# Kernel tuning notes

Measured on AMD Instinct MI355X. Metric: run time of the kernel, lower is better.

The kernel has to match this reference:

```python
"""Hybrid streaming-encoder trunk of DEPTH layers.

Each layer (sandwich RMSNorm around both sub-layers):
  u = RMSNorm(h); one combined input projection u @ w_in whose columns are partitioned into
  head groups: stick-breaking attention (q,k,v), Conformer convolution module (GLU value, gate),
  Griffin RG-LRU block (recurrent branch, gelu gate branch). Each group output is RMS-normalised
  with its own gain, the groups are concatenated and passed through one output projection,
  post-normalised and added to the residual. Then a sandwich-normalised dense SwiGLU FFN.
All mixers are frame-causal (hence chunk-causal for CHUNK-frame chunks).

Inputs: x (BATCH, SEQ, D_MODEL) float32; per-layer parameters stacked on a leading DEPTH axis.
Output: (BATCH, SEQ, D_MODEL).
"""
import jax
import jax.numpy as jnp
from jax import lax

D_MODEL = 2048
BATCH = 4
SEQ = 2048
DEPTH = 4

Q_BLOCK = 128
ATTN_WIDTH = D_MODEL // 2
ATTN_HEAD_DIM = 128
ATTN_HEADS = ATTN_WIDTH // ATTN_HEAD_DIM
CONV_CH = D_MODEL // 4
DW_CONV_LEN = 31
LRU_WIDTH = D_MODEL // 4
LRU_BLOCKS = 4
LRU_BLOCK_DIM = LRU_WIDTH // LRU_BLOCKS
LRU_CONV_LEN = 4
LRU_C = 8.0
MIX_WIDTH = ATTN_WIDTH + CONV_CH + LRU_WIDTH
IN_COLS = 3 * ATTN_WIDTH + 2 * CONV_CH + 2 * LRU_WIDTH
SPLITS = [ATTN_WIDTH, 2 * ATTN_WIDTH, 3 * ATTN_WIDTH,
          3 * ATTN_WIDTH + CONV_CH, 3 * ATTN_WIDTH + 2 * CONV_CH,
          3 * ATTN_WIDTH + 2 * CONV_CH + LRU_WIDTH]
D_FF = -(-8 * D_MODEL // (3 * 256)) * 256
EPS = 1e-6


def rms_norm(x, g):
    xf = x.astype(jnp.float32)
    y = xf * lax.rsqrt(jnp.mean(xf * xf, axis=-1, keepdims=True) + EPS)
    return (y * g.astype(jnp.float32)).astype(x.dtype)


def layer_norm(x, g, b):
    xf = x.astype(jnp.float32)
    mu = jnp.mean(xf, axis=-1, keepdims=True)
    xc = xf - mu
    y = xc * lax.rsqrt(jnp.mean(xc * xc, axis=-1, keepdims=True) + EPS)
    return (y * g.astype(jnp.float32) + b.astype(jnp.float32)).astype(x.dtype)


def causal_depthwise_conv(x, w, b):
    width, ch = w.shape
    y = lax.conv_general_dilated(x, w[:, None, :].astype(x.dtype), window_strides=(1,),
                                 padding=[(width - 1, 0)],
                                 dimension_numbers=('NWC', 'WIO', 'NWC'),
                                 feature_group_count=ch)
    return y + b.astype(x.dtype)


def stick_breaking_attention(q, k, v):
    _, s_len, _, dh = q.shape
    scale = dh ** -0.5
    outs = []
    for blk in range(s_len // Q_BLOCK):
        q0 = blk * Q_BLOCK
        kv_len = q0 + Q_BLOCK
        qb = q[:, q0:kv_len].astype(jnp.float32)
        kb = k[:, :kv_len].astype(jnp.float32)
        vb = v[:, :kv_len].astype(jnp.float32)
        z = jnp.einsum('bqhd,bkhd->bhqk', qb, kb) * scale
        q_pos = q0 + jnp.arange(Q_BLOCK)
        k_pos = jnp.arange(kv_len)
        mask = k_pos[None, :] < q_pos[:, None]
        log_keep = jnp.where(mask, jax.nn.log_sigmoid(-z), 0.0)
        log_later = lax.cumsum(log_keep, axis=3, reverse=True) - log_keep
        log_w = jax.nn.log_sigmoid(z) + log_later
        w = jnp.where(mask, jnp.exp(log_w), 0.0)
        outs.append(jnp.einsum('bhqk,bkhd->bqhd', w, vb))
    return jnp.concatenate(outs, axis=1).astype(v.dtype)


def conformer_conv(c_val, c_gate, dw_w, dw_b, ln_g, ln_b):
    u = c_val * jax.nn.sigmoid(c_gate)
    u = causal_depthwise_conv(u, dw_w, dw_b)
    u = layer_norm(u, ln_g, ln_b)
    return jax.nn.silu(u)


def griffin_recurrent(r_x, r_y, conv_w, conv_b, w_a, b_a, w_i, b_i, lam):
    xr = causal_depthwise_conv(r_x, conv_w, conv_b)
    bsz, s_len, width = xr.shape
    xb = xr.reshape(bsz, s_len, LRU_BLOCKS, LRU_BLOCK_DIM)
    gate_a = jnp.einsum('bsni,nio->bsno', xb, w_a).reshape(bsz, s_len, width) + b_a
    gate_i = jnp.einsum('bsni,nio->bsno', xb, w_i).reshape(bsz, s_len, width) + b_i
    r = jax.nn.sigmoid(gate_a.astype(jnp.float32))
    i = jax.nn.sigmoid(gate_i.astype(jnp.float32))
    log_a = -LRU_C * r * jax.nn.softplus(-lam.astype(jnp.float32))
    a = jnp.exp(log_a)
    b = jnp.sqrt(-jnp.expm1(2.0 * log_a)) * (i * xr.astype(jnp.float32))

    def combine(left, right):
        a1, b1 = left
        a2, b2 = right
        return a1 * a2, a2 * b1 + b2

    _, h = lax.associative_scan(combine, (a, b), axis=1)
    return (h * jax.nn.gelu(r_y.astype(jnp.float32))).astype(r_x.dtype)


def setup_inputs(seed: int = 0) -> dict:
    key = jax.random.key(seed)
    ks = jax.random.split(key, 25)
    f32 = jnp.float32

    def nrm(k, shape, scale):
        return jax.random.normal(k, shape, f32) * scale

    def gain(k, shape):
        return 1.0 + 0.02 * jax.random.normal(k, shape, f32)

    u = jax.random.uniform(ks[20], (DEPTH, LRU_WIDTH), f32, 0.9, 0.999)
    a_base = u ** (1.0 / LRU_C)
    lam = jnp.log(a_base) - jnp.log1p(-a_base)
    return {
        'x': jax.random.normal(ks[0], (BATCH, SEQ, D_MODEL), f32),
        'w_in': nrm(ks[1], (DEPTH, D_MODEL, IN_COLS), D_MODEL ** -0.5),
        'w_out': nrm(ks[2], (DEPTH, MIX_WIDTH, D_MODEL), MIX_WIDTH ** -0.5),
        'g_pre_mix': gain(ks[3], (DEPTH, D_MODEL)),
        'g_post_mix': gain(ks[4], (DEPTH, D_MODEL)),
        'g_pre_ffn': gain(ks[5], (DEPTH, D_MODEL)),
        'g_post_ffn': gain(ks[6], (DEPTH, D_MODEL)),
        'g_attn_grp': gain(ks[7], (DEPTH, ATTN_WIDTH)),
        'g_conv_grp': gain(ks[8], (DEPTH, CONV_CH)),
        'g_lru_grp': gain(ks[9], (DEPTH, LRU_WIDTH)),
        'dw_conv_w': nrm(ks[10], (DEPTH, DW_CONV_LEN, CONV_CH), DW_CONV_LEN ** -0.5),
        'dw_conv_b': nrm(ks[11], (DEPTH, CONV_CH), 0.01),
        'conv_ln_g': gain(ks[12], (DEPTH, CONV_CH)),
        'conv_ln_b': nrm(ks[13], (DEPTH, CONV_CH), 0.01),
        'lru_conv_w': nrm(ks[14], (DEPTH, LRU_CONV_LEN, LRU_WIDTH), LRU_CONV_LEN ** -0.5),
        'lru_conv_b': nrm(ks[15], (DEPTH, LRU_WIDTH), 0.01),
        'lru_w_a': nrm(ks[16], (DEPTH, LRU_BLOCKS, LRU_BLOCK_DIM, LRU_BLOCK_DIM), LRU_BLOCK_DIM ** -0.5),
        'lru_b_a': nrm(ks[17], (DEPTH, LRU_WIDTH), 0.01),
        'lru_w_i': nrm(ks[18], (DEPTH, LRU_BLOCKS, LRU_BLOCK_DIM, LRU_BLOCK_DIM), LRU_BLOCK_DIM ** -0.5),
        'lru_b_i': nrm(ks[19], (DEPTH, LRU_WIDTH), 0.01),
        'lru_lambda': lam,
        'w_gate': nrm(ks[21], (DEPTH, D_MODEL, D_FF), D_MODEL ** -0.5),
        'w_up': nrm(ks[22], (DEPTH, D_MODEL, D_FF), D_MODEL ** -0.5),
        'w_down': nrm(ks[23], (DEPTH, D_FF, D_MODEL), D_FF ** -0.5),
    }


def reference(x, w_in, w_out, g_pre_mix, g_post_mix, g_pre_ffn, g_post_ffn,
              g_attn_grp, g_conv_grp, g_lru_grp, dw_conv_w, dw_conv_b, conv_ln_g, conv_ln_b,
              lru_conv_w, lru_conv_b, lru_w_a, lru_b_a, lru_w_i, lru_b_i, lru_lambda,
              w_gate, w_up, w_down):
    bsz, s_len, _ = x.shape
    heads = (bsz, s_len, ATTN_HEADS, ATTN_HEAD_DIM)
    h = x
    for l in range(DEPTH):
        u = rms_norm(h, g_pre_mix[l])
        proj = jnp.einsum('bsd,dc->bsc', u, w_in[l])
        q, k, v, c_val, c_gate, r_x, r_y = jnp.split(proj, SPLITS, axis=-1)
        y_attn = stick_breaking_attention(q.reshape(heads), k.reshape(heads),
                                          v.reshape(heads)).reshape(bsz, s_len, ATTN_WIDTH)
        y_conv = conformer_conv(c_val, c_gate, dw_conv_w[l], dw_conv_b[l],
                                conv_ln_g[l], conv_ln_b[l])
        y_lru = griffin_recurrent(r_x, r_y, lru_conv_w[l], lru_conv_b[l], lru_w_a[l], lru_b_a[l],
                                  lru_w_i[l], lru_b_i[l], lru_lambda[l])
        mixed = jnp.concatenate([rms_norm(y_attn, g_attn_grp[l]),
                                 rms_norm(y_conv, g_conv_grp[l]),
                                 rms_norm(y_lru, g_lru_grp[l])], axis=-1)
        h = h + rms_norm(jnp.einsum('bsc,cd->bsd', mixed, w_out[l]), g_post_mix[l])
        u = rms_norm(h, g_pre_ffn[l])
        f = jax.nn.silu(jnp.einsum('bsd,df->bsf', u, w_gate[l])) * jnp.einsum('bsd,df->bsf', u, w_up[l])
        h = h + rms_norm(jnp.einsum('bsf,fd->bsd', f, w_down[l]), g_post_ffn[l])
    return h
```

## Files before the change

kernel.hip:

```cpp
#include <hip/hip_runtime.h>
#include <hip/hip_cooperative_groups.h>
#include <cstdio>
#include <cstdint>
namespace cg = cooperative_groups;
namespace pg8 {
#define PG8_LAS __attribute__((address_space(3)))
typedef unsigned short bf16_t;
typedef short bf16x8 __attribute__((ext_vector_type(8)));
typedef float f32x4 __attribute__((ext_vector_type(4)));
typedef unsigned u32x4 __attribute__((ext_vector_type(4)));
constexpr int BM = 256, BK = 64, HALF = 128, HTB = HALF * BK * 2  , STAGE_BYTES = 8 * HTB, NXCD = 8, WGM = 8;

__host__ __device__ __forceinline__ int lds_byte(int r, int c) { const int st = (r >> 4) * 2 + (c >> 5), rr = r & 15, cc = c & 31, ob = rr * 64 + cc * 2; return st * 1024 + (ob ^ (((ob >> 9) & 1) << 5)); }
__host__ __device__ __forceinline__ void stage_rc(int b, int& R, int& C) { const int st = b / 1024, sb = b % 1024, swz = sb ^ (((sb >> 9) & 1) << 5); R = (st >> 1) * 16 + swz / 64; C = (st & 1) * 32 + (swz % 64) / 2; }
__host__ __device__ __forceinline__ int perm32(int rho) { const int n = rho >> 4, i = rho & 15; return 8 * (i >> 2) + 4 * n + (i & 3); }

struct Unit { int pm, pn; };
struct Gemm { const bf16_t* A; const bf16_t* Bt; int M, N, K; };

struct StaticOrder {
    int nM, nN, nwg, G, c;
    __host__ __device__ void init(int M, int N, int G_, int c_) { nM = M / BM; nN = N / BM; nwg = nM * nN; G = G_; c = c_; }
    __host__ __device__ bool next(int i, Unit& u) const {
        const long L = (long)i * G + c; if (L >= nwg) return false;
        int wgid = (int)L; { const int q = nwg / NXCD, r = nwg % NXCD, xcd = wgid % NXCD, off = wgid / NXCD; wgid = (xcd < r ? xcd * (q + 1) : r * (q + 1) + (xcd - r) * q) + off; }
        const int nig = WGM * nN, gid = wgid / nig, fm = gid * WGM, gsz = (nM - fm) < WGM ? (nM - fm) : WGM;
        u.pm = fm + ((wgid % nig) % gsz); u.pn = (wgid % nig) / gsz; return true;
    }
    __device__ __forceinline__ void a_ready(const Unit&) const {}
    __device__ __forceinline__ void done(const Unit&) const {}
};


__device__ __forceinline__ float fast_sigmoid(float x) { return __builtin_amdgcn_rcpf(1.0f + __expf(-x)); }
__device__ __forceinline__ unsigned cvt2(float lo, float hi) { typedef float f2_t __attribute__((ext_vector_type(2))); typedef __bf16 b2_t __attribute__((ext_vector_type(2))); f2_t v = {lo, hi}; b2_t b = __builtin_convertvector(v, b2_t); return __builtin_bit_cast(unsigned, b); }

template <int MODE, size_t OFF0, size_t OFF1, size_t OFF2> struct EpiWs {
    static constexpr bool PERM = (MODE != 3), AFTER_DRAIN = false;
    unsigned char* ws;
    __device__ __forceinline__ void operator()(const f32x4 (&acc)[2][2][4][2], const Unit& u, int wr, int wc, int fr, int fq) const {
        const int row0 = u.pm * BM + wr * 64 + fr;
        if constexpr (MODE == 3) {
            float* C = (float*)(ws + OFF0); constexpr int ldc = 2048; const int col0 = u.pn * BM + wc * 32 + 4 * fq;
#pragma unroll
            for (int ai = 0; ai < 2; ++ai)
#pragma unroll
                for (int m = 0; m < 4; ++m) { float* rowp = C + (size_t)(row0 + ai * HALF + m * 16) * ldc + col0;
#pragma unroll
                    for (int bj = 0; bj < 2; ++bj)
#pragma unroll
                        for (int n = 0; n < 2; ++n) *(f32x4*)(rowp + bj * HALF + n * 16) = acc[ai][bj][m][n]; }
        } else {
            const bool pair = (MODE == 2) || (MODE == 0 && u.pn >= 8 && u.pn < 12);
            if (pair) {
                constexpr int ld1 = (MODE == 2) ? 5632 : 512; constexpr int t1 = (MODE == 2) ? 0 : 8; constexpr bool swiglu = (MODE == 2);
                bf16_t* base = (bf16_t*)(ws + OFF1) + (size_t)row0 * ld1 + (u.pn - t1) * 128 + wc * 32 + 8 * fq;
#pragma unroll
                for (int ai = 0; ai < 2; ++ai)
#pragma unroll
                    for (int m = 0; m < 4; ++m) { bf16_t* rowp = base + (size_t)(ai * HALF + m * 16) * ld1;
                        float r[8];
#pragma unroll
                        for (int n = 0; n < 2; ++n)
#pragma unroll
                            for (int j = 0; j < 4; ++j) { const float x0 = acc[ai][0][m][n][j], x1 = acc[ai][1][m][n][j]; const float s = fast_sigmoid(x1); r[4 * n + j] = swiglu ? x0 * x1 * s : x0 * s; }
                        u32x4 w; w.x = cvt2(r[0], r[1]); w.y = cvt2(r[2], r[3]); w.z = cvt2(r[4], r[5]); w.w = cvt2(r[6], r[7]);
                        *(u32x4*)rowp = w; }
            } else {
                bf16_t* base; int ld, colt;
                if (MODE == 1) { base = (bf16_t*)(ws + OFF0); ld = 8192; colt = u.pn * BM; }
                else if (u.pn < 8) { base = (bf16_t*)(ws + OFF0); ld = 2048; colt = u.pn * BM; } else { base = (bf16_t*)(ws + OFF2); ld = 1024; colt = (u.pn - 12) * BM; }
                base += (size_t)row0 * ld + colt + wc * 32 + 8 * fq;
#pragma unroll
                for (int ai = 0; ai < 2; ++ai)
#pragma unroll
                    for (int m = 0; m < 4; ++m) { bf16_t* rowp = base + (size_t)(ai * HALF + m * 16) * ld;
#pragma unroll
                        for (int bj = 0; bj < 2; ++bj) { const f32x4 v0 = acc[ai][bj][m][0], v1 = acc[ai][bj][m][1];
                            u32x4 w; w.x = cvt2(v0[0], v0[1]); w.y = cvt2(v0[2], v0[3]); w.z = cvt2(v1[0], v1[1]); w.w = cvt2(v1[2], v1[3]);
                            *(u32x4*)(rowp + bj * HALF) = w; } }
            }
        }
    }
};
template <class Epi, class Sched, bool ALIGN_EPI = false, bool SP2 = false>
__device__ __forceinline__ void gemm_phase(PG8_LAS unsigned char* lds, const Gemm g, const Sched& S, const Epi& E) {
    const int tid = threadIdx.x, wid = __builtin_amdgcn_readfirstlane(tid >> 6), lane = tid & 63, wr = wid >> 2, wc = wid & 3, fr = lane & 15, fq = lane >> 4;
    const int K = g.K, nt = K / BK;
    unsigned voffA[2], voffB[2];
#pragma unroll
    for (int i = 0; i < 2; ++i) { int R, C; stage_rc(tid * 16 + i * 8192, R, C); const int Rb = Epi::PERM ? ((R & ~31) + perm32(R & 31)) : R;
        voffA[i] = (unsigned)(R * K + C) * 2u; voffB[i] = (unsigned)(Rb * K + C) * 2u; }
    const size_t kstep = (size_t)(BK * 2);
    const size_t hstep = (size_t)HALF * K * 2;
    const size_t tstep = 2 * hstep;
    const unsigned ldsw = (unsigned)wid * 1024u;
    const int aoff = lds_byte(wr * 64 + fr, fq * 8), boff = lds_byte(wc * 32 + fr, fq * 8);
#define PG8_SA(b, h) (((b) * 2 + (h)) * HTB)
#define PG8_SB(b, h) ((4 + (b) * 2 + (h)) * HTB)
#define PG8_STAGE(bufoff, gbase, voff) do { _Pragma("unroll") for (int _i = 0; _i < 2; ++_i) \
        __builtin_amdgcn_global_load_lds((const unsigned*)((const char*)(gbase) + (voff)[_i]), (PG8_LAS unsigned*)(lds + (bufoff) + ldsw + _i * 8192), 16, 0, 0); } while (0)
#define PG8_LDA(dst, b, h) do { _Pragma("unroll") for (int m = 0; m < 4; ++m) _Pragma("unroll") for (int k = 0; k < 2; ++k) dst[m][k] = *(const PG8_LAS bf16x8*)(lds + PG8_SA(b, h) + aoff + m * 2048 + k * 1024); } while (0)
#define PG8_LDB(dst, b, h) do { _Pragma("unroll") for (int n = 0; n < 2; ++n) _Pragma("unroll") for (int k = 0; k < 2; ++k) dst[n][k] = *(const PG8_LAS bf16x8*)(lds + PG8_SB(b, h) + boff + n * 2048 + k * 1024); } while (0)
#define PG8_MMA(ai, bj, At, Bt) do { __builtin_amdgcn_s_setprio(1); _Pragma("unroll") for (int m = 0; m < 4; ++m) _Pragma("unroll") for (int n = 0; n < 2; ++n) _Pragma("unroll") for (int k = 0; k < 2; ++k) \
        acc[ai][bj][m][n] = __builtin_amdgcn_mfma_f32_16x16x32_bf16(Bt[n][k], At[m][k], acc[ai][bj][m][n], 0, 0, 0); __builtin_amdgcn_s_setprio(0); } while (0)
#define PG8_WAIT_V(n) asm volatile("s_waitcnt vmcnt(" #n ")" ::: "memory")
#define PG8_WAIT_L(n) asm volatile("s_waitcnt lgkmcnt(" #n ")" ::: "memory")
#define PG8_BAR __builtin_amdgcn_s_barrier()
#define PG8_SCHED __builtin_amdgcn_sched_barrier(0)
    Unit cur, nxt; int ui = 0;
    if (!S.next(0, cur)) return;
    f32x4 acc[2][2][4][2];
#pragma unroll
    for (int a = 0; a < 2; ++a)
#pragma unroll
        for (int b = 0; b < 2; ++b)
#pragma unroll
            for (int m = 0; m < 4; ++m)
#pragma unroll
                for (int n = 0; n < 2; ++n) acc[a][b][m][n] = (f32x4){0.f, 0.f, 0.f, 0.f};
    bf16x8 At[4][2], B0[2][2], B1[2][2];
    const char* cA = (const char*)g.A + (size_t)cur.pm * tstep; const char* cB = (const char*)g.Bt + (size_t)cur.pn * tstep;
    S.a_ready(cur);
    if constexpr (SP2) {
        PG8_STAGE(PG8_SB(0, 0), cB, voffB); PG8_STAGE(PG8_SB(0, 1), cB + hstep, voffB); PG8_STAGE(PG8_SA(0, 0), cA, voffA); PG8_STAGE(PG8_SA(0, 1), cA + hstep, voffA);
        if (wr == 1) PG8_BAR;
        PG8_WAIT_V(2); PG8_BAR;
        PG8_STAGE(PG8_SB(1, 0), cB + kstep, voffB); PG8_STAGE(PG8_SA(1, 0), cA + kstep, voffA); PG8_STAGE(PG8_SB(1, 1), cB + hstep + kstep, voffB);
        PG8_WAIT_V(6); PG8_BAR;
    } else {
        PG8_STAGE(PG8_SB(0, 0), cB, voffB); PG8_STAGE(PG8_SA(0, 0), cA, voffA); PG8_STAGE(PG8_SB(0, 1), cB + hstep, voffB); PG8_STAGE(PG8_SA(0, 1), cA + hstep, voffA);
        if (wr == 1) PG8_BAR;
        PG8_WAIT_V(4); PG8_BAR;
        PG8_STAGE(PG8_SB(1, 0), cB + kstep, voffB); PG8_STAGE(PG8_SA(1, 0), cA + kstep, voffA); PG8_STAGE(PG8_SB(1, 1), cB + hstep + kstep, voffB);
        PG8_WAIT_V(6); PG8_BAR;
    }
    for (;;) {
        const bool has_next = S.next(ui + 1, nxt);
        const char* nA = has_next ? (const char*)g.A + (size_t)nxt.pm * tstep : cA; const char* nB = has_next ? (const char*)g.Bt + (size_t)nxt.pn * tstep : cB;
        for (int t = 0; t < nt; t += 2) {
            const bool last = (t == nt - 2);
            const char* a1 = cA + (size_t)(t + 1) * kstep;
            const char* a2 = last ? nA : cA + (size_t)(t + 2) * kstep; const char* b2 = last ? nB : cB + (size_t)(t + 2) * kstep;
            const char* a3 = a2 + kstep; const char* b3 = b2 + kstep;
            if (last && has_next) S.a_ready(nxt);
            if constexpr (SP2) {
            PG8_LDB(B0, 0, 0); PG8_LDB(B1, 0, 1); PG8_SCHED; PG8_LDA(At, 0, 0); PG8_STAGE(PG8_SA(1, 1), a1 + hstep, voffA);
            PG8_WAIT_V(8); PG8_WAIT_L(0); PG8_BAR; PG8_MMA(0, 0, At, B0); PG8_MMA(0, 1, At, B1); PG8_BAR; PG8_SCHED;
            PG8_LDA(At, 0, 1); PG8_STAGE(PG8_SB(0, 0), b2, voffB); PG8_STAGE(PG8_SB(0, 1), b2 + hstep, voffB); PG8_STAGE(PG8_SA(0, 0), a2, voffA);
            PG8_WAIT_V(8); PG8_WAIT_L(0); PG8_BAR; PG8_MMA(1, 0, At, B0); PG8_MMA(1, 1, At, B1); PG8_BAR; PG8_SCHED;
            PG8_LDB(B0, 1, 0); PG8_LDB(B1, 1, 1); PG8_SCHED; PG8_LDA(At, 1, 0); PG8_STAGE(PG8_SA(0, 1), a2 + hstep, voffA);
            PG8_WAIT_V(8); PG8_WAIT_L(0); PG8_BAR; PG8_MMA(0, 0, At, B0); PG8_MMA(0, 1, At, B1); PG8_BAR; PG8_SCHED;
            PG8_LDA(At, 1, 1); PG8_STAGE(PG8_SB(1, 0), b3, voffB); PG8_STAGE(PG8_SB(1, 1), b3 + hstep, voffB); PG8_STAGE(PG8_SA(1, 0), a3, voffA);
            PG8_WAIT_V(8); PG8_WAIT_L(0); PG8_BAR; PG8_MMA(1, 0, At, B0); PG8_MMA(1, 1, At, B1); PG8_BAR; PG8_SCHED;
            } else {
            PG8_LDB(B0, 0, 0); PG8_SCHED; PG8_LDA(At, 0, 0); PG8_STAGE(PG8_SA(1, 1), a1 + hstep, voffA);
            PG8_WAIT_L(8); PG8_BAR; PG8_WAIT_L(0); PG8_MMA(0, 0, At, B0); PG8_BAR; PG8_SCHED;
            PG8_LDB(B1, 0, 1); PG8_STAGE(PG8_SB(0, 0), b2, voffB);
            PG8_BAR; PG8_WAIT_L(0); PG8_MMA(0, 1, At, B1); PG8_BAR;
            PG8_LDA(At, 0, 1); PG8_STAGE(PG8_SA(0, 0), a2, voffA);
            PG8_BAR; PG8_WAIT_L(0); PG8_MMA(1, 0, At, B0); PG8_BAR; PG8_SCHED;
            PG8_STAGE(PG8_SB(0, 1), b2 + hstep, voffB);
            PG8_WAIT_V(6); PG8_BAR; PG8_MMA(1, 1, At, B1); PG8_BAR;
            PG8_LDB(B0, 1, 0); PG8_SCHED; PG8_LDA(At, 1, 0); PG8_STAGE(PG8_SA(0, 1), a2 + hstep, voffA);
            PG8_WAIT_L(8); PG8_BAR; PG8_WAIT_L(0); PG8_MMA(0, 0, At, B0); PG8_BAR; PG8_SCHED;
            PG8_LDB(B1, 1, 1); PG8_STAGE(PG8_SB(1, 0), b3, voffB);
            PG8_BAR; PG8_WAIT_L(0); PG8_MMA(0, 1, At, B1); PG8_BAR;
            PG8_LDA(At, 1, 1); PG8_STAGE(PG8_SA(1, 0), a3, voffA);
            PG8_BAR; PG8_WAIT_L(0); PG8_MMA(1, 0, At, B0); PG8_BAR; PG8_SCHED;
            PG8_STAGE(PG8_SB(1, 1), b3 + hstep, voffB);
            PG8_WAIT_V(6); PG8_BAR; PG8_MMA(1, 1, At, B1); PG8_BAR;
            }
        }
        if constexpr (ALIGN_EPI) { if (wr == 0) PG8_BAR; }
        if constexpr (!Epi::AFTER_DRAIN) { E(acc, cur, wr, wc, fr, fq); S.done(cur); }
        if (!has_next) break;
#pragma unroll
        for (int a = 0; a < 2; ++a)
#pragma unroll
            for (int b = 0; b < 2; ++b)
#pragma unroll
                for (int m = 0; m < 4; ++m)
#pragma unroll
                    for (int n = 0; n < 2; ++n) acc[a][b][m][n] = (f32x4){0.f, 0.f, 0.f, 0.f};
        cur = nxt; cA = nA; cB = nB; ++ui;
        if constexpr (ALIGN_EPI) { if (wr == 1) PG8_BAR; }
    }
    PG8_WAIT_V(0);
    if constexpr (!ALIGN_EPI) { if (wr == 0) PG8_BAR; }
    PG8_BAR;
    if constexpr (Epi::AFTER_DRAIN) { E.fused(acc, cur, wr, wc, fr, fq, lds, wid, lane); S.done(cur); }
#undef PG8_SA
#undef PG8_SB
#undef PG8_STAGE
#undef PG8_LDA
#undef PG8_LDB
#undef PG8_MMA
#undef PG8_WAIT_V
#undef PG8_WAIT_L
#undef PG8_BAR
#undef PG8_SCHED
}
}

constexpr int DM = 2048, NB = 4, SEQ = 2048, DEPTH = 4, MTOK = NB * SEQ;
constexpr int INCOLS = 5120, DFF = 5632, NGU = 2 * DFF;
constexpr float EPS = 1e-6f;
constexpr int NWAVES = 8, NTHREADS = 512;
constexpr int LDS_BYTES = 147456;

constexpr size_t MiB = 1u << 20;
constexpr size_t WS_U = 1 * MiB, WS_QK = 33 * MiB, WS_VT = 65 * MiB, WS_UGLU = 81 * MiB, WS_RXY = 89 * MiB, WS_MIXED = 105 * MiB;
constexpr size_t WS_HLOC = 137 * MiB, WS_ACUM = 153 * MiB, WS_SUM = 169 * MiB, WS_O = 170 * MiB, WS_F = 234 * MiB, WS_W = 322 * MiB;
constexpr size_t WL_MAIN = 0, WL_V = 16 * MiB, WL_OUT = 20 * MiB, WL_GU = 28 * MiB, WL_DOWN = 72 * MiB, WL_LRU = 94 * MiB, WL_STRIDE = 95 * MiB;
constexpr size_t WS_END = WS_W + 4 * WL_STRIDE;

#define LAS __attribute__((address_space(3)))
#define DI __device__ __forceinline__
typedef unsigned short bf16;
typedef short bf16x8 __attribute__((ext_vector_type(8)));
typedef float f32x4 __attribute__((ext_vector_type(4)));
typedef float f32x16 __attribute__((ext_vector_type(16)));
typedef unsigned u32x2 __attribute__((ext_vector_type(2)));
typedef unsigned u32x4 __attribute__((ext_vector_type(4)));
#define MFMA32(a, b, c) __builtin_amdgcn_mfma_f32_32x32x16_bf16((a), (b), (c), 0, 0, 0)

DI unsigned pk2(float lo, float hi) { return pg8::cvt2(lo, hi); }
DI float bf2f(unsigned short b) { return __uint_as_float(((unsigned)b) << 16); }
DI float bflo(unsigned w) { return __uint_as_float(w << 16); }
DI float bfhi(unsigned w) { return __uint_as_float(w & 0xffff0000u); }
DI float sigm(float x) { return __builtin_amdgcn_rcpf(1.0f + __expf(-x)); }
DI float wave_sum(float v) {
#pragma unroll
    for (int o = 1; o < 64; o <<= 1) v += __shfl_xor(v, o);
    return v;
}
#define LDS_WAIT() asm volatile("s_waitcnt lgkmcnt(0)" ::: "memory")

struct Args { const float* in[24]; float* out; unsigned char* ws; };

DI void tr_item(const float* __restrict__ src, int pitch, int col0, int k0, const float* __restrict__ gain, bf16* __restrict__ dst, int dpitch, int drow0, LAS float* scr, int lane) {
#pragma unroll 8
    for (int kk = 0; kk < 64; ++kk) scr[kk * 65 + lane] = src[(size_t)(k0 + kk) * pitch + col0 + lane];
    LDS_WAIT();
    const int c = lane & 7;
    float g[8];
#pragma unroll
    for (int j = 0; j < 8; ++j) g[j] = gain ? gain[k0 + 8 * c + j] : 1.0f;
#pragma unroll
    for (int jj = 0; jj < 8; ++jj) { const int n = (lane >> 3) + 8 * jj; const LAS float* s = scr + (8 * c) * 65 + n;
        u32x4 o; o.x = pk2(s[0] * g[0], s[65] * g[1]); o.y = pk2(s[2 * 65] * g[2], s[3 * 65] * g[3]); o.z = pk2(s[4 * 65] * g[4], s[5 * 65] * g[5]); o.w = pk2(s[6 * 65] * g[6], s[7 * 65] * g[7]);
        *(u32x4*)(dst + (size_t)(drow0 + n) * dpitch + k0 + 8 * c) = o; }
    LDS_WAIT();
}
constexpr int IT_MAIN = 32 * 64, IT_V = 32 * 16, IT_OUT = 32 * 32, IT_GU = 32 * 176, IT_DOWN = 88 * 32, IT_LRU = 32;
constexpr int IT_LAYER = IT_MAIN + IT_V + IT_OUT + IT_GU + IT_DOWN + IT_LRU;
DI void convert_item(const __attribute__((address_space(4))) Args* ap, int it, LAS float* scr, int lane) {
    const int l = it / IT_LAYER; int idx = it % IT_LAYER;
    unsigned char* wl = ap->ws + WS_W + (size_t)l * WL_STRIDE;
    if (idx < IT_MAIN) { const int kb = idx / 64, nb = idx % 64, drow0 = nb * 64, pn = drow0 / 256, w = drow0 % 256;
        const int col0 = pn < 8 ? drow0 : (pn < 12 ? (w < 128 ? 3072 + 128 * (pn - 8) + w : 3584 + 128 * (pn - 8) + (w - 128)) : drow0 + 1024);
        tr_item(ap->in[1] + (size_t)l * DM * INCOLS, INCOLS, col0, kb * 64, ap->in[3] + l * DM, (bf16*)(wl + WL_MAIN), DM, drow0, scr, lane); return; }
    idx -= IT_MAIN;
    if (idx < IT_V) { const int kb = idx / 16, nb = idx % 16;
        tr_item(ap->in[1] + (size_t)l * DM * INCOLS, INCOLS, 2048 + nb * 64, kb * 64, ap->in[3] + l * DM, (bf16*)(wl + WL_V), DM, nb * 64, scr, lane); return; }
    idx -= IT_V;
    if (idx < IT_OUT) { const int kb = idx / 32, nb = idx % 32, k0 = kb * 64;
        const float* g = k0 < 1024 ? ap->in[7] + l * 1024 : (k0 < 1536 ? ap->in[8] + l * 512 - 1024 : ap->in[9] + l * 512 - 1536);
        tr_item(ap->in[2] + (size_t)l * DM * DM, DM, nb * 64, k0, g, (bf16*)(wl + WL_OUT), DM, nb * 64, scr, lane); return; }
    idx -= IT_OUT;
    if (idx < IT_GU) { const int kb = idx / 176, nb = idx % 176, drow0 = nb * 64, pn = drow0 / 256, w = drow0 % 256;
        const float* src = (w < 128 ? ap->in[22] : ap->in[21]) + (size_t)l * DM * DFF; const int col0 = 128 * pn + (w & 127);
        tr_item(src, DFF, col0, kb * 64, ap->in[5] + l * DM, (bf16*)(wl + WL_GU), DM, drow0, scr, lane); return; }
    idx -= IT_GU;
    if (idx < IT_DOWN) { const int kb = idx / 32, nb = idx % 32;
        tr_item(ap->in[23] + (size_t)l * DFF * DM, DM, nb * 64, kb * 64, nullptr, (bf16*)(wl + WL_DOWN), DFF, nb * 64, scr, lane); return; }
    idx -= IT_DOWN;
    { const int gate = idx >> 4, n = (idx >> 2) & 3, kb = (idx >> 1) & 1, nb = idx & 1;
        const float* src = (gate ? ap->in[18] : ap->in[16]) + (size_t)l * 4 * 128 * 128 + (size_t)n * 128 * 128;
        tr_item(src, 128, nb * 64, kb * 64, nullptr, (bf16*)(wl + WL_LRU) + (size_t)(gate * 4 + n) * 128 * 128, 128, nb * 64, scr, lane); }
}

DI void row_init(const float* __restrict__ x, float* __restrict__ h, bf16* __restrict__ u, int gw, int ngw, int lane) {
    for (int m = gw; m < MTOK; m += ngw) {
        const f32x4* xr = (const f32x4*)(x + (size_t)m * DM) + lane; f32x4 v[8]; float ss = 0.f;
#pragma unroll
        for (int j = 0; j < 8; ++j) { v[j] = xr[64 * j]; ss += (v[j].x * v[j].x + v[j].y * v[j].y) + (v[j].z * v[j].z + v[j].w * v[j].w); }
        const float r = rsqrtf(wave_sum(ss) * (1.0f / DM) + EPS);
        f32x4* hr = (f32x4*)(h + (size_t)m * DM) + lane; u32x2* ur = (u32x2*)(u + (size_t)m * DM) + lane;
#pragma unroll
        for (int j = 0; j < 8; ++j) { hr[64 * j] = v[j]; u32x2 w; w.x = pk2(v[j].x * r, v[j].y * r); w.y = pk2(v[j].z * r, v[j].w * r); ur[64 * j] = w; }
    }
}
DI void row_res(const float* __restrict__ o, const float* __restrict__ g, float* __restrict__ h, bf16* __restrict__ u, bool write_u, int gw, int ngw, int lane) {
    for (int m = gw; m < MTOK; m += ngw) {
        const f32x4* orow = (const f32x4*)(o + (size_t)m * DM) + lane; f32x4 v[8]; float ss = 0.f;
#pragma unroll
        for (int j = 0; j < 8; ++j) { v[j] = orow[64 * j]; ss += (v[j].x * v[j].x + v[j].y * v[j].y) + (v[j].z * v[j].z + v[j].w * v[j].w); }
        const float r = rsqrtf(wave_sum(ss) * (1.0f / DM) + EPS);
        f32x4* hr = (f32x4*)(h + (size_t)m * DM) + lane; const f32x4* gr = (const f32x4*)g + lane; float s2 = 0.f;
#pragma unroll
        for (int j = 0; j < 8; ++j) { const f32x4 hv = hr[64 * j], gv = gr[64 * j]; v[j] = hv + v[j] * r * gv; hr[64 * j] = v[j]; s2 += (v[j].x * v[j].x + v[j].y * v[j].y) + (v[j].z * v[j].z + v[j].w * v[j].w); }
        if (write_u) { const float r2 = rsqrtf(wave_sum(s2) * (1.0f / DM) + EPS); u32x2* ur = (u32x2*)(u + (size_t)m * DM) + lane;
#pragma unroll
            for (int j = 0; j < 8; ++j) { u32x2 w; w.x = pk2(v[j].x * r2, v[j].y * r2); w.y = pk2(v[j].z * r2, v[j].w * r2); ur[64 * j] = w; } }
    }
}

DI void attn_unit(const bf16* __restrict__ QK, const bf16* __restrict__ VT, bf16* __restrict__ mixed, int b, int qt, LAS float* red, int wave, int lane) {
    const int n = lane & 31, hh = lane >> 5, h = wave;
    const int qpos = qt * 32 + n; const size_t tokq = (size_t)b * SEQ + qpos;
    const bf16* qp = QK + tokq * 2048 + h * 128 + 8 * hh;
    bf16x8 qf[8];
#pragma unroll
    for (int s = 0; s < 8; ++s) qf[s] = *(const bf16x8*)(qp + 16 * s);
    f32x16 o[4];
#pragma unroll
    for (int d = 0; d < 4; ++d)
#pragma unroll
        for (int i = 0; i < 16; ++i) o[d][i] = 0.f;
    float R = 0.f;
    const float scale = 0.08838834764831845f;
    for (int kt = qt; kt >= 0; --kt) {
        const int key0 = kt * 32;
        const bf16* kp = QK + ((size_t)b * SEQ + key0 + n) * 2048 + 1024 + h * 128 + 8 * hh;
        f32x16 s;
#pragma unroll
        for (int i = 0; i < 16; ++i) s[i] = 0.f;
#pragma unroll
        for (int st = 0; st < 8; ++st) { const bf16x8 kf = *(const bf16x8*)(kp + 16 * st); s = MFMA32(kf, qf[st], s); }
        float lk[16], lw[16];
#pragma unroll
        for (int i = 0; i < 16; ++i) { const float z = s[i] * scale; const int kpos = key0 + 8 * (i >> 2) + 4 * hh + (i & 3);
            const float sp = fmaxf(z, 0.f) + __logf(1.0f + __expf(-fabsf(z)));
            lk[i] = (kpos < qpos) ? -sp : 0.f; lw[i] = (kpos < qpos) ? (z - sp) : -1.0e30f; }
        float gt[4], og[4];
#pragma unroll
        for (int c = 0; c < 4; ++c) { gt[c] = (lk[4 * c] + lk[4 * c + 1]) + (lk[4 * c + 2] + lk[4 * c + 3]); og[c] = __shfl_xor(gt[c], 32); }
        float run = R; float w[16];
#pragma unroll
        for (int c = 3; c >= 0; --c) {
            const float c3 = run + (hh == 0 ? og[c] : 0.f), c2 = c3 + lk[4 * c + 3], c1 = c2 + lk[4 * c + 2], c0 = c1 + lk[4 * c + 1];
            w[4 * c + 3] = __expf(lw[4 * c + 3] + c3); w[4 * c + 2] = __expf(lw[4 * c + 2] + c2); w[4 * c + 1] = __expf(lw[4 * c + 1] + c1); w[4 * c] = __expf(lw[4 * c] + c0);
            run += gt[c] + og[c];
        }
        R = run;
        const bf16* vbase = VT + (size_t)(h * 128 + n) * MTOK + (size_t)b * SEQ + key0 + 4 * hh;
#pragma unroll
        for (int ks = 0; ks < 2; ++ks) {
            u32x4 p; p.x = pk2(w[8 * ks], w[8 * ks + 1]); p.y = pk2(w[8 * ks + 2], w[8 * ks + 3]); p.z = pk2(w[8 * ks + 4], w[8 * ks + 5]); p.w = pk2(w[8 * ks + 6], w[8 * ks + 7]);
            const bf16x8 pf = __builtin_bit_cast(bf16x8, p);
#pragma unroll
            for (int dt = 0; dt < 4; ++dt) { const bf16* vp = vbase + (size_t)(32 * dt) * MTOK + 16 * ks;
                const u32x2 lo = *(const u32x2*)vp, hi = *(const u32x2*)(vp + 8); u32x4 vv; vv.x = lo.x; vv.y = lo.y; vv.z = hi.x; vv.w = hi.y;
                o[dt] = MFMA32(__builtin_bit_cast(bf16x8, vv), pf, o[dt]); }
        }
        if (__all(R < -110.0f)) break;
    }
    float ss = 0.f;
#pragma unroll
    for (int d = 0; d < 4; ++d)
#pragma unroll
        for (int i = 0; i < 16; ++i) ss += o[d][i] * o[d][i];
    ss += __shfl_xor(ss, 32);
    if (hh == 0) red[wave * 32 + n] = ss;
    __syncthreads();
    float tot = 0.f;
#pragma unroll
    for (int w8 = 0; w8 < 8; ++w8) tot += red[w8 * 32 + n];
    const float r = rsqrtf(tot * (1.0f / 1024.0f) + EPS);
    bf16* op = mixed + tokq * 2048 + h * 128 + 4 * hh;
#pragma unroll
    for (int dt = 0; dt < 4; ++dt)
#pragma unroll
        for (int c = 0; c < 4; ++c) { u32x2 wv; wv.x = pk2(o[dt][4 * c] * r, o[dt][4 * c + 1] * r); wv.y = pk2(o[dt][4 * c + 2] * r, o[dt][4 * c + 3] * r);
            *(u32x2*)(op + 32 * dt + 8 * c) = wv; }
    __syncthreads();
}

DI void conv_unit(const bf16* __restrict__ UGLU, const float* __restrict__ dww, const float* __restrict__ dwb, const float* __restrict__ lng, const float* __restrict__ lnb,
                  bf16* __restrict__ mixed, int t0, LAS unsigned char* lds, int tid, int wave, int lane) {
    LAS bf16* Xin = (LAS bf16*)lds;
    LAS float* Y = (LAS float*)(lds + 63488);
    const int bstart = (t0 / SEQ) * SEQ;
    for (int r = wave; r < 62; r += 8) { const int tok = t0 - 30 + r; u32x4 v = {0u, 0u, 0u, 0u};
        if (tok >= bstart) v = *(const u32x4*)(UGLU + (size_t)tok * 512 + lane * 8);
        *(LAS u32x4*)(Xin + r * 512 + lane * 8) = v; }
    __syncthreads();
    const int c = tid;
    float in[62];
#pragma unroll
    for (int r = 0; r < 62; ++r) in[r] = bf2f(Xin[r * 512 + c]);
    float acc[32]; const float bias = dwb[c];
#pragma unroll
    for (int t = 0; t < 32; ++t) acc[t] = bias;
#pragma unroll
    for (int j = 0; j < 31; ++j) { const float wj = dww[j * 512 + c];
#pragma unroll
        for (int t = 0; t < 32; ++t) acc[t] += wj * in[t + j]; }
#pragma unroll
    for (int t = 0; t < 32; ++t) Y[t * 512 + c] = acc[t];
    __syncthreads();
    const f32x4 g0 = *(const f32x4*)(lng + 4 * lane), g1 = *(const f32x4*)(lng + 256 + 4 * lane), b0 = *(const f32x4*)(lnb + 4 * lane), b1 = *(const f32x4*)(lnb + 256 + 4 * lane);
    for (int t = wave; t < 32; t += 8) {
        f32x4 v0 = *(const LAS f32x4*)(Y + t * 512 + 4 * lane), v1 = *(const LAS f32x4*)(Y + t * 512 + 256 + 4 * lane);
        const float mean = wave_sum((v0.x + v0.y) + (v0.z + v0.w) + (v1.x + v1.y) + (v1.z + v1.w)) * (1.0f / 512.0f);
        v0 = v0 - mean; v1 = v1 - mean;
        const float var = wave_sum((v0.x * v0.x + v0.y * v0.y) + (v0.z * v0.z + v0.w * v0.w) + (v1.x * v1.x + v1.y * v1.y) + (v1.z * v1.z + v1.w * v1.w)) * (1.0f / 512.0f);
        const float rs = rsqrtf(var + EPS);
        v0 = v0 * rs * g0 + b0; v1 = v1 * rs * g1 + b1;
        float ss = 0.f;
#pragma unroll
        for (int e = 0; e < 4; ++e) { v0[e] = v0[e] * sigm(v0[e]); v1[e] = v1[e] * sigm(v1[e]); ss += v0[e] * v0[e] + v1[e] * v1[e]; }
        const float r2 = rsqrtf(wave_sum(ss) * (1.0f / 512.0f) + EPS);
        bf16* op = mixed + (size_t)(t0 + t) * 2048 + 1024 + 4 * lane;
        u32x2 w0, w1; w0.x = pk2(v0.x * r2, v0.y * r2); w0.y = pk2(v0.z * r2, v0.w * r2); w1.x = pk2(v1.x * r2, v1.y * r2); w1.y = pk2(v1.z * r2, v1.w * r2);
        *(u32x2*)op = w0; *(u32x2*)(op + 256) = w1;
    }
    __syncthreads();
}

DI void lru1_unit(const bf16* __restrict__ RXY, const float* __restrict__ cw, const float* __restrict__ cb, const bf16* __restrict__ Wl, const float* __restrict__ ba, const float* __restrict__ bi,
                  const float* __restrict__ lam, float* __restrict__ HLOC, float* __restrict__ ACUM, float* __restrict__ SUMA, float* __restrict__ SUMH, int t0, LAS unsigned char* lds, int tid, int wave, int lane) {
    constexpr int XP = 520;
    LAS bf16* X = (LAS bf16*)lds;
    const int bstart = (t0 / SEQ) * SEQ;
    { const int c = tid; const float w0 = cw[c], w1 = cw[512 + c], w2 = cw[1024 + c], w3 = cw[1536 + c], bb = cb[c];
        float x[35];
#pragma unroll
        for (int r = 0; r < 35; ++r) { const int tok = t0 - 3 + r; x[r] = (tok >= bstart) ? bf2f(RXY[(size_t)tok * 1024 + c]) : 0.f; }
#pragma unroll
        for (int t = 0; t < 32; ++t) { const float xr = bb + (w0 * x[t] + w1 * x[t + 1]) + (w2 * x[t + 2] + w3 * x[t + 3]); X[t * XP + c] = (bf16)(pk2(xr, 0.f) & 0xffffu); } }
    __syncthreads();
    const int n = wave >> 1, half = wave & 1, tl = lane & 31, hh = lane >> 5;
    f32x16 acc[2][2];
#pragma unroll
    for (int g = 0; g < 2; ++g)
#pragma unroll
        for (int mt = 0; mt < 2; ++mt)
#pragma unroll
            for (int i = 0; i < 16; ++i) acc[g][mt][i] = 0.f;
#pragma unroll
    for (int s = 0; s < 8; ++s) { const bf16x8 bfr = *(const LAS bf16x8*)(X + tl * XP + 128 * n + 16 * s + 8 * hh);
#pragma unroll
        for (int g = 0; g < 2; ++g)
#pragma unroll
            for (int mt = 0; mt < 2; ++mt) { const bf16* wp = Wl + ((size_t)(g * 4 + n) * 128 + 64 * half + 32 * mt + tl) * 128 + 16 * s + 8 * hh;
                acc[g][mt] = MFMA32(*(const bf16x8*)wp, bfr, acc[g][mt]); } }
    const int chunk = t0 / 32;
#pragma unroll
    for (int mt = 0; mt < 2; ++mt)
#pragma unroll
        for (int cg4 = 0; cg4 < 4; ++cg4) {
            const int ch0 = 128 * n + 64 * half + 32 * mt + 8 * cg4 + 4 * hh;
            const u32x2 xw = *(const LAS u32x2*)(X + tl * XP + ch0);
            const float xr[4] = {bflo(xw.x), bfhi(xw.x), bflo(xw.y), bfhi(xw.y)};
            const f32x4 ba4 = *(const f32x4*)(ba + ch0), bi4 = *(const f32x4*)(bi + ch0), lam4 = *(const f32x4*)(lam + ch0);
            float av[4], bv[4];
#pragma unroll
            for (int e = 0; e < 4; ++e) { const int i = 4 * cg4 + e;
                const float r = sigm(acc[0][mt][i] + ba4[e]), ig = sigm(acc[1][mt][i] + bi4[e]);
                const float sp = log1pf(expf(-lam4[e]));
                const float la = -8.0f * r * sp;
                av[e] = expf(la); bv[e] = sqrtf(-expm1f(2.0f * la)) * (ig * xr[e]); }
#pragma unroll
            for (int d = 1; d < 32; d <<= 1)
#pragma unroll
                for (int e = 0; e < 4; ++e) { const float ap = __shfl_up(av[e], d, 32), bp = __shfl_up(bv[e], d, 32);
                    if (tl >= d) { bv[e] = av[e] * bp + bv[e]; av[e] = av[e] * ap; } }
            const size_t off = (size_t)(t0 + tl) * 512 + ch0;
            *(f32x4*)(HLOC + off) = (f32x4){bv[0], bv[1], bv[2], bv[3]};
            *(f32x4*)(ACUM + off) = (f32x4){av[0], av[1], av[2], av[3]};
            if (tl == 31) { *(f32x4*)(SUMA + (size_t)chunk * 512 + ch0) = (f32x4){av[0], av[1], av[2], av[3]}; *(f32x4*)(SUMH + (size_t)chunk * 512 + ch0) = (f32x4){bv[0], bv[1], bv[2], bv[3]}; }
        }
    __syncthreads();
}

DI void lru2_unit(const bf16* __restrict__ RXY, const float* __restrict__ HLOC, const float* __restrict__ ACUM, const float* __restrict__ SUMA, const float* __restrict__ SUMH,
                  bf16* __restrict__ mixed, int t0, LAS unsigned char* lds, int tid, int wave, int lane) {
    LAS float* carry = (LAS float*)lds;
    const int b = t0 / SEQ, cidx = (t0 % SEQ) / 32;
    { const float* sa = SUMA + (size_t)(b * 64) * 512 + tid; const float* sh = SUMH + (size_t)(b * 64) * 512 + tid; float cr = 0.f;
#pragma unroll 4
        for (int k = 0; k < cidx; ++k) cr = sa[(size_t)k * 512] * cr + sh[(size_t)k * 512];
        carry[tid] = cr; }
    __syncthreads();
    for (int t = wave; t < 32; t += 8) { const size_t tok = (size_t)t0 + t; float y[8]; float ss = 0.f;
#pragma unroll
        for (int jj = 0; jj < 2; ++jj) { const int ch = 4 * lane + 256 * jj;
            const f32x4 hl = *(const f32x4*)(HLOC + tok * 512 + ch), ac = *(const f32x4*)(ACUM + tok * 512 + ch), cr = *(const LAS f32x4*)(carry + ch);
            const u32x2 rw = *(const u32x2*)(RXY + tok * 1024 + 512 + ch); const float ry[4] = {bflo(rw.x), bfhi(rw.x), bflo(rw.y), bfhi(rw.y)};
#pragma unroll
            for (int e = 0; e < 4; ++e) { const float hv = hl[e] + ac[e] * cr[e]; const float x = ry[e];
                const float u2 = 1.5957691216057308f * (x + 0.044715f * x * x * x);
                const float yv = hv * (x * sigm(u2)); y[4 * jj + e] = yv; ss += yv * yv; } }
        const float r = rsqrtf(wave_sum(ss) * (1.0f / 512.0f) + EPS);
        bf16* op = mixed + tok * 2048 + 1536 + 4 * lane;
        u32x2 w0, w1; w0.x = pk2(y[0] * r, y[1] * r); w0.y = pk2(y[2] * r, y[3] * r); w1.x = pk2(y[4] * r, y[5] * r); w1.y = pk2(y[6] * r, y[7] * r);
        *(u32x2*)op = w0; *(u32x2*)(op + 256) = w1;
    }
    __syncthreads();
}

#ifdef SKIP_GEMM
#define GEMMCALL if (0)
#else
#define GEMMCALL
#endif
#define PHASE_PTRS() unsigned z_, zv_; asm volatile("v_mov_b32 %0, 0" : "=v"(zv_)); z_ = __builtin_amdgcn_readfirstlane(zv_); \
    const int tidp = (int)threadIdx.x + (int)zv_, lanep = tidp & 63, wavep = __builtin_amdgcn_readfirstlane(tidp >> 6), gwp = bx * NWAVES + wavep; (void)lanep; (void)gwp; \
    const __attribute__((address_space(4))) Args* ap = (const __attribute__((address_space(4))) Args*)((const __attribute__((address_space(4))) char*)__builtin_amdgcn_kernarg_segment_ptr() + z_); \
    unsigned char* ws = ap->ws; const unsigned char* wl = ws + WS_W + (size_t)l * WL_STRIDE; (void)wl; const int Gp = G + (int)z_, bxp = bx + (int)z_; (void)Gp; (void)bxp
__global__ void __launch_bounds__(NTHREADS, 2) fwd_megakernel(Args a) {
    extern __shared__ __attribute__((aligned(16))) unsigned char lds_raw[];
    cg::grid_group grid = cg::this_grid();
    LAS unsigned char* lds = (LAS unsigned char*)lds_raw;
    const int tid = threadIdx.x, lane = tid & 63, wave = __builtin_amdgcn_readfirstlane(tid >> 6);
    const int G = gridDim.x, bx = blockIdx.x, gw = bx * NWAVES + wave, ngw = G * NWAVES;

    { const int l = 0; PHASE_PTRS(); LAS float* scr = (LAS float*)(lds + wavep * 16640);
#ifndef SKIP_CVT
        for (int it = gwp; it < DEPTH * IT_LAYER; it += ngw) convert_item(ap, it, scr, lanep);
#endif
        row_init(ap->in[0], ap->out, (bf16*)(ws + WS_U), gwp, ngw, lanep); }
    grid.sync();

#pragma unroll 1
    for (int l = 0; l < DEPTH; ++l) {
        { PHASE_PTRS(); pg8::Gemm g{(const pg8::bf16_t*)(ws + WS_U), (const pg8::bf16_t*)(wl + WL_MAIN), MTOK, 4096, DM}; pg8::StaticOrder S; S.init(MTOK, 4096, Gp, bxp);
            typedef pg8::EpiWs<0, WS_QK, WS_UGLU, WS_RXY> EpiT; EpiT E{ws};
            GEMMCALL pg8::gemm_phase<EpiT, pg8::StaticOrder, true, true>(lds, g, S, E); }
        { PHASE_PTRS(); pg8::Gemm g{(const pg8::bf16_t*)(wl + WL_V), (const pg8::bf16_t*)(ws + WS_U), 1024, MTOK, DM}; pg8::StaticOrder S; S.init(1024, MTOK, Gp, bxp);
            typedef pg8::EpiWs<1, WS_VT, 0, 0> EpiT; EpiT E{ws};
            GEMMCALL pg8::gemm_phase<EpiT, pg8::StaticOrder, true, true>(lds, g, S, E); }
        grid.sync();
#pragma unroll 1
        for (int unit = bx; unit < 256; unit += G) {
#ifndef SKIP_ATTN
            { PHASE_PTRS(); attn_unit((const bf16*)(ws + WS_QK), (const bf16*)(ws + WS_VT), (bf16*)(ws + WS_MIXED), unit >> 6, unit & 63, (LAS float*)lds, wavep, lanep); }
#endif
#ifndef SKIP_CONV
            { PHASE_PTRS(); conv_unit((const bf16*)(ws + WS_UGLU), ap->in[10] + (size_t)l * 31 * 512, ap->in[11] + l * 512, ap->in[12] + l * 512, ap->in[13] + l * 512, (bf16*)(ws + WS_MIXED), unit * 32, lds, tidp, wavep, lanep); }
#endif
#ifndef SKIP_LRU1
            { PHASE_PTRS(); float* SUMA = (float*)(ws + WS_SUM);
              lru1_unit((const bf16*)(ws + WS_RXY), ap->in[14] + (size_t)l * 4 * 512, ap->in[15] + l * 512, (const bf16*)(wl + WL_LRU), ap->in[17] + l * 512, ap->in[19] + l * 512, ap->in[20] + l * 512,
                      (float*)(ws + WS_HLOC), (float*)(ws + WS_ACUM), SUMA, SUMA + 256 * 512, unit * 32, lds, tidp, wavep, lanep); }
#endif
        }
        grid.sync();
#pragma unroll 1
        for (int unit = bx; unit < 256; unit += G) { PHASE_PTRS(); float* SUMA = (float*)(ws + WS_SUM);
            lru2_unit((const bf16*)(ws + WS_RXY), (const float*)(ws + WS_HLOC), (const float*)(ws + WS_ACUM), SUMA, SUMA + 256 * 512, (bf16*)(ws + WS_MIXED), unit * 32, lds, tidp, wavep, lanep); }
        grid.sync();
        { PHASE_PTRS(); pg8::Gemm g{(const pg8::bf16_t*)(ws + WS_MIXED), (const pg8::bf16_t*)(wl + WL_OUT), MTOK, DM, DM}; pg8::StaticOrder S; S.init(MTOK, DM, Gp, bxp);
            typedef pg8::EpiWs<3, WS_O, 0, 0> EpiT; EpiT E{ws};
            GEMMCALL pg8::gemm_phase<EpiT, pg8::StaticOrder, true, true>(lds, g, S, E); }
        grid.sync();
        { PHASE_PTRS(); row_res((const float*)(ws + WS_O), ap->in[4] + l * DM, ap->out, (bf16*)(ws + WS_U), true, gwp, ngw, lanep); }
        grid.sync();
        { PHASE_PTRS(); pg8::Gemm g{(const pg8::bf16_t*)(ws + WS_U), (const pg8::bf16_t*)(wl + WL_GU), MTOK, NGU, DM}; pg8::StaticOrder S; S.init(MTOK, NGU, Gp, bxp);
            typedef pg8::EpiWs<2, 0, WS_F, 0> EpiT; EpiT E{ws};
            GEMMCALL pg8::gemm_phase<EpiT, pg8::StaticOrder, true, true>(lds, g, S, E); }
        grid.sync();
        { PHASE_PTRS(); pg8::Gemm g{(const pg8::bf16_t*)(ws + WS_F), (const pg8::bf16_t*)(wl + WL_DOWN), MTOK, DM, DFF}; pg8::StaticOrder S; S.init(MTOK, DM, Gp, bxp);
            typedef pg8::EpiWs<3, WS_O, 0, 0> EpiT; EpiT E{ws};
            GEMMCALL pg8::gemm_phase<EpiT, pg8::StaticOrder, true, true>(lds, g, S, E); }
        grid.sync();
        { PHASE_PTRS(); row_res((const float*)(ws + WS_O), ap->in[6] + l * DM, ap->out, (bf16*)(ws + WS_U), l + 1 < DEPTH, gwp, ngw, lanep); }
        if (l + 1 < DEPTH) grid.sync();
    }
}

extern "C" void kernel_launch(void* const* d_in, const int* in_sizes, int n_in, void* d_out, int out_size, void* d_ws, size_t ws_size, hipStream_t stream) {
    static int grid = 0;
    if (grid == 0) {
        if (n_in != 24 || out_size != MTOK * DM || ws_size < WS_END) { fprintf(stderr, "kernel_launch: unexpected shapes (n_in %d out %d ws %zu)\n", n_in, out_size, ws_size); grid = -1; return; }
        int dev = 0, cus = 0, per_cu = 0;
        (void)hipGetDevice(&dev); (void)hipDeviceGetAttribute(&cus, hipDeviceAttributeMultiprocessorCount, dev);
        (void)hipFuncSetAttribute((const void*)fwd_megakernel, hipFuncAttributeMaxDynamicSharedMemorySize, LDS_BYTES);
        if (hipOccupancyMaxActiveBlocksPerMultiprocessor(&per_cu, (const void*)fwd_megakernel, NTHREADS, LDS_BYTES) != hipSuccess || per_cu < 1) per_cu = 1;
        (void)hipGetLastError();
        grid = cus * per_cu; if (grid > 256) grid = 256; if (grid < 1) grid = 256;
    }
    if (grid < 0) return;
    Args a{};
    for (int i = 0; i < 24; ++i) a.in[i] = (const float*)d_in[i];
    a.out = (float*)d_out; a.ws = (unsigned char*)d_ws;
    void* args[] = {&a};
    hipError_t e = hipLaunchCooperativeKernel((const void*)fwd_megakernel, dim3(grid), dim3(NTHREADS), args, LDS_BYTES, stream);
    if (e != hipSuccess) fprintf(stderr, "kernel_launch: cooperative launch failed: %s (grid %d)\n", hipGetErrorString(e), grid);
}
```

Before: 4.751 ms.

## Replace cooperative grid.sync with hierarchical per-XCD atomic barrier

Swaps the cooperative-groups grid barriers inside the layer loop for a custom two-level barrier. Workgroups first count arrivals per XCD (identified via a hardware register), then one leader per XCD joins a top-level counter. The goal is to cut cross-die atomic traffic and sync latency at the roughly nine grid-wide barriers per layer. It adds a memset of the control block before each launch, spin loops with a timeout fallback, and risks memory-ordering bugs. It also adds probe macros (duplicated syncs, mixer and convert loops) that are off by default.

```diff
diff --git a/kernel.hip b/kernel.hip
--- a/kernel.hip
+++ b/kernel.hip
@@ -210,6 +210,7 @@
 constexpr int LDS_BYTES = 147456;
 
 constexpr size_t MiB = 1u << 20;
+constexpr size_t WS_CTL = 0, CTL_BYTES = 16384;
 constexpr size_t WS_U = 1 * MiB, WS_QK = 33 * MiB, WS_VT = 65 * MiB, WS_UGLU = 81 * MiB, WS_RXY = 89 * MiB, WS_MIXED = 105 * MiB;
 constexpr size_t WS_HLOC = 137 * MiB, WS_ACUM = 153 * MiB, WS_SUM = 169 * MiB, WS_O = 170 * MiB, WS_F = 234 * MiB, WS_W = 322 * MiB;
 constexpr size_t WL_MAIN = 0, WL_V = 16 * MiB, WL_OUT = 20 * MiB, WL_GU = 28 * MiB, WL_DOWN = 72 * MiB, WL_LRU = 94 * MiB, WL_STRIDE = 95 * MiB;
@@ -502,10 +503,90 @@
     __syncthreads();
 }
 
+#define RLX_AGENT __ATOMIC_RELAXED, __HIP_MEMORY_SCOPE_AGENT
+#define VM_WAIT() asm volatile("s_waitcnt vmcnt(0)" ::: "memory")
+#define XB_TMO      128
+#define XB_XCNT(j)  (256  + 64 * (j))
+#define XB_XSUB(j)  (1280 + 64 * (j))
+#define XB_XGEN(j)  (2304 + 64 * (j))
+#define XB_TOP      3328
+#define XB_TOPGEN   3392
+#define XCD_BAR_WORDS 3456
+#define XB_SPIN_CAP (1u << 18)
+
+__device__ __forceinline__ unsigned xb_ld(unsigned* p)              { return __hip_atomic_load(p, __ATOMIC_RELAXED, __HIP_MEMORY_SCOPE_AGENT); }
+__device__ __forceinline__ unsigned xb_add(unsigned* p, unsigned v) { return __hip_atomic_fetch_add(p, v, __ATOMIC_RELAXED, __HIP_MEMORY_SCOPE_AGENT); }
+__device__ __forceinline__ unsigned xb_xcc_id() { return (unsigned)__builtin_amdgcn_s_getreg((3 << 11) | 20) & 0xFu; }
+#define XB_SPIN(cond, bar) do { unsigned _sp = 0; while (cond) { __builtin_amdgcn_s_sleep(1); \
+    if ((++_sp & 255u) == 0u) { if (xb_ld(&(bar)[XB_TMO])) break; if (_sp > XB_SPIN_CAP) { atomicAdd(&(bar)[XB_TMO], 1u); break; } } } } while (0)
+
+struct XcdBarrier {
+    unsigned* bar; unsigned x;
+    volatile LAS unsigned* st;
+};
+
+__device__ __forceinline__ XcdBarrier xcd_barrier_post(unsigned* bar, volatile LAS unsigned* st) {
+    XcdBarrier b; b.bar = bar; b.x = xb_xcc_id(); b.st = st;
+    if (threadIdx.x == 0) (void)xb_add(&bar[XB_XCNT(b.x)], 1u);
+    return b;
+}
+__device__ __forceinline__ void xcd_barrier_complete(unsigned* bar, unsigned x, unsigned& nloc, unsigned& nx) {
+    const unsigned G = gridDim.x * gridDim.y * gridDim.z;
+    unsigned sum, cnt, mine, sp = 0u;
+    for (;;) {
+        sum = 0u; cnt = 0u; mine = 0u;
+#pragma unroll
+        for (unsigned j = 0; j < 16; ++j) { const unsigned c = xb_ld(&bar[XB_XCNT(j)]); sum += c; cnt += (c > 0u) ? 1u : 0u; mine = (j == x) ? c : mine; }
+        if (sum == G) break;
+        __builtin_amdgcn_s_sleep(1);
+        if ((++sp & 255u) == 0u) { if (xb_ld(&bar[XB_TMO])) break; if (sp > XB_SPIN_CAP) { atomicAdd(&bar[XB_TMO], 1u); break; } }
+    }
+    nloc = mine > 0u ? mine : 1u; nx = cnt > 0u ? cnt : 1u;
+}
+
+__device__ __forceinline__ void xcd_barrier(const XcdBarrier& b) {
+    asm volatile("s_waitcnt vmcnt(0)" ::: "memory");
+    __syncthreads();
+    if (threadIdx.x == 0) {
+        unsigned* bar = b.bar;
+        __builtin_amdgcn_s_waitcnt(0);
+        unsigned nloc = b.st[0], nx = b.st[1];
+        if (nloc == 0u) { xcd_barrier_complete(bar, b.x, nloc, nx); b.st[0] = nloc; b.st[1] = nx; }
+        const unsigned old = xb_add(&bar[XB_XSUB(b.x)], 1u);
+        const unsigned gen = old / nloc;
+        if (old + 1u == (gen + 1u) * nloc) {
+            __builtin_amdgcn_fence(__ATOMIC_RELEASE, "agent");
+            asm volatile("s_waitcnt vmcnt(0)" ::: "memory");
+            const unsigned og = xb_add(&bar[XB_TOP], 1u);
+            const unsigned tg = og / nx;
+            if (og + 1u == (tg + 1u) * nx) xb_add(&bar[XB_TOPGEN], 1u);
+            else XB_SPIN(xb_ld(&bar[XB_TOPGEN]) == tg, bar);
+            __builtin_amdgcn_fence(__ATOMIC_ACQUIRE, "agent");
+            xb_add(&bar[XB_XGEN(b.x)], 1u);
+            asm volatile("s_waitcnt vmcnt(0)" ::: "memory");
+        } else {
+            XB_SPIN(xb_ld(&bar[XB_XGEN(b.x)]) == gen, bar);
+            __builtin_amdgcn_fence(__ATOMIC_ACQUIRE, "agent");
+            asm volatile("s_waitcnt vmcnt(0)" ::: "memory");
+        }
+    }
+    __syncthreads();
+}
+
 #ifdef SKIP_GEMM
 #define GEMMCALL if (0)
 #else
 #define GEMMCALL
+#endif
+#ifdef PROBE_SYNC2
+#define GSYNC() do { xcd_barrier(xbar); xcd_barrier(xbar); } while (0)
+#else
+#define GSYNC() xcd_barrier(xbar)
+#endif
+#ifdef PROBE_MIX2
+#define MIXREP 2
+#else
+#define MIXREP 1
 #endif
 #define PHASE_PTRS() unsigned z_, zv_; asm volatile("v_mov_b32 %0, 0" : "=v"(zv_)); z_ = __builtin_amdgcn_readfirstlane(zv_); \
     const int tidp = (int)threadIdx.x + (int)zv_, lanep = tidp & 63, wavep = __builtin_amdgcn_readfirstlane(tidp >> 6), gwp = bx * NWAVES + wavep; (void)lanep; (void)gwp; \
@@ -517,10 +598,18 @@
     LAS unsigned char* lds = (LAS unsigned char*)lds_raw;
     const int tid = threadIdx.x, lane = tid & 63, wave = __builtin_amdgcn_readfirstlane(tid >> 6);
     const int G = gridDim.x, bx = blockIdx.x, gw = bx * NWAVES + wave, ngw = G * NWAVES;
+    (void)gw; (void)lane;
+    volatile LAS unsigned* xst = (volatile LAS unsigned*)(lds + LDS_BYTES - 64);
+    if (tid < 16) xst[tid] = 0u;
+    __syncthreads();
+    const XcdBarrier xbar = xcd_barrier_post((unsigned*)(a.ws + WS_CTL), xst);
 
     { const int l = 0; PHASE_PTRS(); LAS float* scr = (LAS float*)(lds + wavep * 16640);
 #ifndef SKIP_CVT
         for (int it = gwp; it < DEPTH * IT_LAYER; it += ngw) convert_item(ap, it, scr, lanep);
+#ifdef PROBE_CVT2
+        for (int it = gwp; it < DEPTH * IT_LAYER; it += ngw) convert_item(ap, it, scr, lanep);
+#endif
 #endif
         row_init(ap->in[0], ap->out, (bf16*)(ws + WS_U), gwp, ngw, lanep); }
     grid.sync();
@@ -533,7 +622,9 @@
         { PHASE_PTRS(); pg8::Gemm g{(const pg8::bf16_t*)(wl + WL_V), (const pg8::bf16_t*)(ws + WS_U), 1024, MTOK, DM}; pg8::StaticOrder S; S.init(1024, MTOK, Gp, bxp);
             typedef pg8::EpiWs<1, WS_VT, 0, 0> EpiT; EpiT E{ws};
             GEMMCALL pg8::gemm_phase<EpiT, pg8::StaticOrder, true, true>(lds, g, S, E); }
-        grid.sync();
+        GSYNC();
+#pragma unroll 1
+        for (int rep = 0; rep < MIXREP; ++rep)
 #pragma unroll 1
         for (int unit = bx; unit < 256; unit += G) {
 #ifndef SKIP_ATTN
@@ -548,27 +639,27 @@
                       (float*)(ws + WS_HLOC), (float*)(ws + WS_ACUM), SUMA, SUMA + 256 * 512, unit * 32, lds, tidp, wavep, lanep); }
 #endif
         }
-        grid.sync();
+        GSYNC();
 #pragma unroll 1
         for (int unit = bx; unit < 256; unit += G) { PHASE_PTRS(); float* SUMA = (float*)(ws + WS_SUM);
             lru2_unit((const bf16*)(ws + WS_RXY), (const float*)(ws + WS_HLOC), (const float*)(ws + WS_ACUM), SUMA, SUMA + 256 * 512, (bf16*)(ws + WS_MIXED), unit * 32, lds, tidp, wavep, lanep); }
-        grid.sync();
+        GSYNC();
         { PHASE_PTRS(); pg8::Gemm g{(const pg8::bf16_t*)(ws + WS_MIXED), (const pg8::bf16_t*)(wl + WL_OUT), MTOK, DM, DM}; pg8::StaticOrder S; S.init(MTOK, DM, Gp, bxp);
             typedef pg8::EpiWs<3, WS_O, 0, 0> EpiT; EpiT E{ws};
             GEMMCALL pg8::gemm_phase<EpiT, pg8::StaticOrder, true, true>(lds, g, S, E); }
-        grid.sync();
+        GSYNC();
         { PHASE_PTRS(); row_res((const float*)(ws + WS_O), ap->in[4] + l * DM, ap->out, (bf16*)(ws + WS_U), true, gwp, ngw, lanep); }
-        grid.sync();
+        GSYNC();
         { PHASE_PTRS(); pg8::Gemm g{(const pg8::bf16_t*)(ws + WS_U), (const pg8::bf16_t*)(wl + WL_GU), MTOK, NGU, DM}; pg8::StaticOrder S; S.init(MTOK, NGU, Gp, bxp);
             typedef pg8::EpiWs<2, 0, WS_F, 0> EpiT; EpiT E{ws};
             GEMMCALL pg8::gemm_phase<EpiT, pg8::StaticOrder, true, true>(lds, g, S, E); }
-        grid.sync();
+        GSYNC();
         { PHASE_PTRS(); pg8::Gemm g{(const pg8::bf16_t*)(ws + WS_F), (const pg8::bf16_t*)(wl + WL_DOWN), MTOK, DM, DFF}; pg8::StaticOrder S; S.init(MTOK, DM, Gp, bxp);
             typedef pg8::EpiWs<3, WS_O, 0, 0> EpiT; EpiT E{ws};
             GEMMCALL pg8::gemm_phase<EpiT, pg8::StaticOrder, true, true>(lds, g, S, E); }
-        grid.sync();
+        GSYNC();
         { PHASE_PTRS(); row_res((const float*)(ws + WS_O), ap->in[6] + l * DM, ap->out, (bf16*)(ws + WS_U), l + 1 < DEPTH, gwp, ngw, lanep); }
-        if (l + 1 < DEPTH) grid.sync();
+        if (l + 1 < DEPTH) GSYNC();
     }
 }
 
@@ -587,6 +678,7 @@
     Args a{};
     for (int i = 0; i < 24; ++i) a.in[i] = (const float*)d_in[i];
     a.out = (float*)d_out; a.ws = (unsigned char*)d_ws;
+    if (hipMemsetAsync((char*)d_ws + WS_CTL, 0, CTL_BYTES, stream) != hipSuccess) { fprintf(stderr, "kernel_launch: memset failed\n"); return; }
     void* args[] = {&a};
     hipError_t e = hipLaunchCooperativeKernel((const void*)fwd_megakernel, dim3(grid), dim3(NTHREADS), args, LDS_BYTES, stream);
     if (e != hipSuccess) fprintf(stderr, "kernel_launch: cooperative launch failed: %s (grid %d)\n", hipGetErrorString(e), grid);
```

Result: faster. 4.235 ms (-10.9%).
